# Performance work log

Measured on AMD Instinct MI355X. Metric: run time of the kernel, lower is better.

The kernel has to match this reference:

```python
import jax, jax.numpy as jnp
from jax import lax
import numpy as np


D_MODEL = 1024
BATCH = 16
SEQ = 256
DEPTH = 4
DEC_BATCH = 2
DEC_SEQ = 4096
PAST_LEN = 512

GRID_W = 64
GROUP_W = 256
D_MIX = 4 * GROUP_W
HEAD_DIM = 64
A_HEADS = 4
CHUNK = 128
C_Q_HEADS = 4
C_KV_HEADS = 2
C_GROUPS = C_Q_HEADS // C_KV_HEADS
WINDOW = 128
QBLK = 128
D_HEADS = 4
WIN_R = 8
WIN_C = 16
CONV_W = 3
ROPE_BASE = 10000.0
EPS = 1e-6
NEG = -1e30
SPLIT_SIZES = (GROUP_W, GROUP_W, GROUP_W,
               GROUP_W, GROUP_W, GROUP_W, GROUP_W,
               C_Q_HEADS * HEAD_DIM, C_KV_HEADS * HEAD_DIM, C_KV_HEADS * HEAD_DIM, GROUP_W,
               D_HEADS * HEAD_DIM, D_HEADS * HEAD_DIM, D_HEADS * HEAD_DIM, GROUP_W)
D_IN = 7 * GROUP_W + (C_Q_HEADS + 2 * C_KV_HEADS) * HEAD_DIM + GROUP_W + 3 * D_HEADS * HEAD_DIM + GROUP_W


def rmsnorm(x, g):
    xf = x.astype(jnp.float32)
    y = xf * lax.rsqrt(jnp.mean(xf * xf, axis=-1, keepdims=True) + EPS)
    return (y * g.astype(jnp.float32)).astype(x.dtype)


def modulate(x, cond, g, w_mod, b_mod):
    mod = jax.nn.silu(cond) @ w_mod + b_mod
    shift, scale, gate = jnp.split(mod[:, None, :], 3, axis=-1)
    return rmsnorm(x, g) * (1 + scale) + shift, gate


def split_proj(p):
    idx = [int(i) for i in np.cumsum(SPLIT_SIZES)[:-1]]
    return jnp.split(p, idx, axis=-1)


def rope1d(x, pos):
    half = x.shape[-1] // 2
    freqs = ROPE_BASE ** (-jnp.arange(half, dtype=jnp.float32) / half)
    ang = pos.astype(jnp.float32)[:, None] * freqs
    cos = jnp.cos(ang)[:, None, :].astype(x.dtype)
    sin = jnp.sin(ang)[:, None, :].astype(x.dtype)
    x1, x2 = x[..., :half], x[..., half:]
    return jnp.concatenate([x1 * cos - x2 * sin, x1 * sin + x2 * cos], axis=-1)


def rope2d(x):
    t = jnp.arange(x.shape[1])
    half = x.shape[-1] // 2
    return jnp.concatenate([rope1d(x[..., :half], t // GRID_W),
                            rope1d(x[..., half:], t % GRID_W)], axis=-1)


def sink_softmax(s, sink):
    s = s.astype(jnp.float32)
    sink = sink.astype(jnp.float32)
    m = jnp.maximum(jnp.max(s, axis=-1, keepdims=True), sink)
    e = jnp.exp(s - m)
    return e / (jnp.sum(e, axis=-1, keepdims=True) + jnp.exp(sink - m))


def chunk_mlp(u, v, w_s, b_s):
    B, T, _ = v.shape
    n = T // CHUNK
    vh = v.reshape(B, n, CHUNK, A_HEADS, HEAD_DIM)
    vf = vh.astype(jnp.float32)
    vh = (vf * lax.rsqrt(jnp.mean(vf * vf, axis=-1, keepdims=True) + EPS)).astype(v.dtype)
    mixed = jnp.einsum('hpq,bnqhd->bnphd', w_s, vh) + b_s.T[None, None, :, :, None]
    return u * mixed.reshape(B, T, GROUP_W)


def short_conv(bg, cg, h, w_conv):
    xc = cg * h
    xp = jnp.pad(xc, ((0, 0), (1, 1), (0, 0)))
    y = w_conv[0] * xp[:, :-2] + w_conv[1] * xp[:, 1:-1] + w_conv[2] * xp[:, 2:]
    return bg * y


def dense_attn(q, k, v, sink):
    B, L, Hkv, G, dh = q.shape
    nb = L // QBLK
    scale = dh ** -0.5
    qb = jnp.moveaxis(q.reshape(B, nb, QBLK, Hkv, G, dh), 1, 0)

    def block(qi):
        s = jnp.einsum('bqhgd,bkhd->bhgqk', qi, k).astype(jnp.float32) * scale
        if sink is None:
            p = jax.nn.softmax(s, axis=-1)
        else:
            p = sink_softmax(s, sink.reshape(Hkv, G)[None, :, :, None, None])
        return jnp.einsum('bhgqk,bkhd->bqhgd', p.astype(v.dtype), v)

    o = lax.map(block, qb)
    return jnp.moveaxis(o, 0, 1).reshape(B, L, Hkv * G * dh)


def window_attn(q, k, v, kc, vc, sink):
    B, T, Hq, dh = q.shape
    nb = T // QBLK
    scale = dh ** -0.5
    qb = q.reshape(B, nb, QBLK, C_KV_HEADS, C_GROUPS, dh)
    pad = ((0, 0), (QBLK, QBLK), (0, 0), (0, 0))
    kp = jnp.pad(k, pad).reshape(B, nb + 2, QBLK, C_KV_HEADS, dh)
    vp = jnp.pad(v, pad).reshape(B, nb + 2, QBLK, C_KV_HEADS, dh)
    kw = jnp.concatenate([kp[:, :-2], kp[:, 1:-1], kp[:, 2:]], axis=2)
    vw = jnp.concatenate([vp[:, :-2], vp[:, 1:-1], vp[:, 2:]], axis=2)
    n = np.arange(nb)[:, None, None]
    p = np.arange(QBLK)[None, :, None]
    j = np.arange(3 * QBLK)[None, None, :]
    kpos = (n - 1) * QBLK + j
    qpos = n * QBLK + p
    mask = jnp.asarray((np.abs(kpos - qpos) <= WINDOW) & (kpos >= 0) & (kpos < T))
    s_loc = jnp.einsum('bnqhgd,bnjhd->bnhgqj', qb, kw).astype(jnp.float32) * scale
    s_loc = jnp.where(mask[None, :, None, None], s_loc, NEG)
    s_ctx = jnp.einsum('bnqhgd,blhd->bnhgql', qb, kc).astype(jnp.float32) * scale
    pr = sink_softmax(jnp.concatenate([s_loc, s_ctx], axis=-1),
                      sink.reshape(C_KV_HEADS, C_GROUPS)[None, None, :, :, None, None]).astype(v.dtype)
    p_loc, p_ctx = pr[..., :3 * QBLK], pr[..., 3 * QBLK:]
    o = (jnp.einsum('bnhgqj,bnjhd->bnqhgd', p_loc, vw)
         + jnp.einsum('bnhgql,blhd->bnqhgd', p_ctx, vc))
    return o.reshape(B, T, Hq * dh)


def neighbourhood_attn(q, k, v, kc, vc, rpb):
    B, T, H, dh = q.shape
    rows = T // GRID_W
    kr = min(WIN_R, rows)
    scale = dh ** -0.5
    qg = q.reshape(B, rows, GRID_W, H, dh)
    kg = k.reshape(B, rows, GRID_W, H, dh)
    vg = v.reshape(B, rows, GRID_W, H, dh)
    cols = np.arange(GRID_W)
    cstart = np.clip(cols - WIN_C // 2, 0, GRID_W - WIN_C)
    col_idx = cstart[:, None] + np.arange(WIN_C)
    dc = col_idx - cols[:, None] + (WIN_C - 1)
    rpb_c = rpb[:, :, dc]

    def one_row(r):
        rs = jnp.clip(r - kr // 2, 0, rows - kr)
        ridx = rs + jnp.arange(kr)
        k_nb = jnp.take(kg, ridx, axis=1)[:, :, col_idx]
        v_nb = jnp.take(vg, ridx, axis=1)[:, :, col_idx]
        qr = lax.dynamic_index_in_dim(qg, r, axis=1, keepdims=False)
        s_loc = jnp.einsum('bchd,brcwhd->bhcrw', qr, k_nb).astype(jnp.float32) * scale
        bias = jnp.transpose(jnp.take(rpb_c, ridx - r + (WIN_R - 1), axis=1), (0, 2, 1, 3))
        s_loc = s_loc + bias[None].astype(jnp.float32)
        s_ctx = jnp.einsum('bchd,blhd->bhcl', qr, kc).astype(jnp.float32) * scale
        s = jnp.concatenate([s_loc.reshape(B, H, GRID_W, kr * WIN_C), s_ctx], axis=-1)
        pr = jax.nn.softmax(s, axis=-1).astype(v.dtype)
        p_loc = pr[..., :kr * WIN_C].reshape(B, H, GRID_W, kr, WIN_C)
        p_ctx = pr[..., kr * WIN_C:]
        return (jnp.einsum('bhcrw,brcwhd->bchd', p_loc, v_nb)
                + jnp.einsum('bhcl,blhd->bchd', p_ctx, vc))

    o = lax.map(one_row, jnp.arange(rows))
    return jnp.moveaxis(o, 0, 1).reshape(B, T, H * dh)


def project(x, cond, g, w_mod, b_mod, w_in):
    h, gate = modulate(x, cond, g, w_mod, b_mod)
    return split_proj(h @ w_in), gate


def branches_ab(parts, w_s, b_s, w_conv):
    au, av, az, bb, bc, bh, bz = parts
    ya = chunk_mlp(au, av, w_s, b_s) * jax.nn.silu(az)
    yb = short_conv(bb, bc, bh, w_conv) * jax.nn.silu(bz)
    return ya, yb


def context_layer(x, c_ctx, g, w_mod, b_mod, w_in, w_out, w_s, b_s, w_conv, sink):
    B, L, _ = x.shape
    parts, gate = project(x, c_ctx[None, :], g, w_mod, b_mod, w_in)
    ya, yb = branches_ab(parts[:7], w_s, b_s, w_conv)
    cq, ck, cv, cz, dq, dk, dv, dz = parts[7:]
    ck = ck.reshape(B, L, C_KV_HEADS, HEAD_DIM)
    cv = cv.reshape(B, L, C_KV_HEADS, HEAD_DIM)
    dk = dk.reshape(B, L, D_HEADS, HEAD_DIM)
    dv = dv.reshape(B, L, D_HEADS, HEAD_DIM)
    yc = dense_attn(cq.reshape(B, L, C_KV_HEADS, C_GROUPS, HEAD_DIM), ck, cv, sink) * jax.nn.silu(cz)
    yd = dense_attn(dq.reshape(B, L, D_HEADS, 1, HEAD_DIM), dk, dv, None) * jax.nn.silu(dz)
    y = jnp.concatenate([ya, yb, yc, yd], axis=-1) @ w_out
    return x + gate * y, ck, cv, dk, dv


def latent_layer(x, c, kc, vc, kd, vd, g, w_mod, b_mod, w_in, w_out, w_s, b_s, w_conv, sink, rpb):
    B, T, _ = x.shape
    parts, gate = project(x, c, g, w_mod, b_mod, w_in)
    ya, yb = branches_ab(parts[:7], w_s, b_s, w_conv)
    cq, ck, cv, cz, dq, dk, dv, dz = parts[7:]
    cq = rope2d(cq.reshape(B, T, C_Q_HEADS, HEAD_DIM))
    ck = rope2d(ck.reshape(B, T, C_KV_HEADS, HEAD_DIM))
    cv = cv.reshape(B, T, C_KV_HEADS, HEAD_DIM)
    yc = window_attn(cq, ck, cv, kc, vc, sink) * jax.nn.silu(cz)
    yd = neighbourhood_attn(dq.reshape(B, T, D_HEADS, HEAD_DIM), dk.reshape(B, T, D_HEADS, HEAD_DIM),
                            dv.reshape(B, T, D_HEADS, HEAD_DIM), kd, vd, rpb) * jax.nn.silu(dz)
    y = jnp.concatenate([ya, yb, yc, yd], axis=-1) @ w_out
    return x + gate * y


def setup_inputs(seed: int = 0) -> dict:
    key = jax.random.key(seed)
    ks = jax.random.split(key, 20)
    nrm = jax.random.normal
    f32 = jnp.float32
    return {
        'x_prompt': nrm(ks[0], (BATCH, SEQ, D_MODEL), f32),
        'x_sample': nrm(ks[1], (DEC_BATCH, DEC_SEQ, D_MODEL), f32),
        'cache_c_k': nrm(ks[2], (DEC_BATCH, DEPTH, PAST_LEN, C_KV_HEADS, HEAD_DIM), f32),
        'cache_c_v': nrm(ks[3], (DEC_BATCH, DEPTH, PAST_LEN, C_KV_HEADS, HEAD_DIM), f32),
        'cache_d_k': nrm(ks[4], (DEC_BATCH, DEPTH, PAST_LEN, D_HEADS, HEAD_DIM), f32),
        'cache_d_v': nrm(ks[5], (DEC_BATCH, DEPTH, PAST_LEN, D_HEADS, HEAD_DIM), f32),
        'c': nrm(ks[6], (DEC_BATCH, D_MODEL), f32),
        'c_ctx': nrm(ks[7], (D_MODEL,), f32),
        'norm_g': 1.0 + 0.02 * nrm(ks[8], (DEPTH, D_MODEL), f32),
        'w_mod': 0.5 * D_MODEL ** -0.5 * nrm(ks[9], (DEPTH, D_MODEL, 3 * D_MODEL), f32),
        'b_mod': 0.02 * nrm(ks[10], (DEPTH, 3 * D_MODEL), f32),
        'w_in': D_MODEL ** -0.5 * nrm(ks[11], (DEPTH, D_MODEL, D_IN), f32),
        'w_out': D_MIX ** -0.5 * nrm(ks[12], (DEPTH, D_MIX, D_MODEL), f32),
        'w_s': CHUNK ** -0.5 * nrm(ks[13], (DEPTH, A_HEADS, CHUNK, CHUNK), f32),
        'b_s': 1.0 + 0.02 * nrm(ks[14], (DEPTH, A_HEADS, CHUNK), f32),
        'w_conv': CONV_W ** -0.5 * nrm(ks[15], (DEPTH, CONV_W, GROUP_W), f32),
        'sink': 0.5 * nrm(ks[16], (DEPTH, C_Q_HEADS), f32),
        'rpb': 0.1 * nrm(ks[17], (DEPTH, D_HEADS, 2 * WIN_R - 1, 2 * WIN_C - 1), f32),
        'final_g': 1.0 + 0.02 * nrm(ks[18], (D_MODEL,), f32),
    }


def reference(x_prompt, x_sample, cache_c_k, cache_c_v, cache_d_k, cache_d_v, c, c_ctx,
              norm_g, w_mod, b_mod, w_in, w_out, w_s, b_s, w_conv, sink, rpb, final_g):
    xp = x_prompt
    xs = x_sample
    ck_list, cv_list, dk_list, dv_list = [], [], [], []
    for l in range(DEPTH):
        xp, ck, cv, dk, dv = context_layer(xp, c_ctx, norm_g[l], w_mod[l], b_mod[l], w_in[l], w_out[l],
                                           w_s[l], b_s[l], w_conv[l], sink[l])
        ck_list.append(ck)
        cv_list.append(cv)
        dk_list.append(dk)
        dv_list.append(dv)
# ... rest of the reference not shown
```

## Files before the change

### kernel.hip

```cpp
#include <hip/hip_runtime.h>
#include <hip/hip_cooperative_groups.h>
#include <cstdio>
#include <cstdint>
namespace cg = cooperative_groups;
namespace pg8 {
#define PG8_LAS __attribute__((address_space(3)))
#define GAS __attribute__((address_space(1)))
typedef unsigned short bf16_t;
typedef short bf16x8 __attribute__((ext_vector_type(8)));
typedef float f32x4 __attribute__((ext_vector_type(4)));
typedef unsigned u32x4 __attribute__((ext_vector_type(4)));
constexpr int BM = 256, BK = 64, HALF = 128, HTB = HALF * BK * 2  , STAGE_BYTES = 8 * HTB, NXCD = 8, WGM = 8;

__host__ __device__ __forceinline__ int lds_byte(int r, int c) { const int st = (r >> 4) * 2 + (c >> 5), rr = r & 15, cc = c & 31, ob = rr * 64 + cc * 2; return st * 1024 + (ob ^ (((ob >> 9) & 1) << 5)); }
__host__ __device__ __forceinline__ void stage_rc(int b, int& R, int& C) { const int st = b / 1024, sb = b % 1024, swz = sb ^ (((sb >> 9) & 1) << 5); R = (st >> 1) * 16 + swz / 64; C = (st & 1) * 32 + (swz % 64) / 2; }
__host__ __device__ __forceinline__ int perm32(int rho) { const int n = rho >> 4, i = rho & 15; return 8 * (i >> 2) + 4 * n + (i & 3); }

struct Unit { int pm, pn; };
struct Gemm { const bf16_t* A; const bf16_t* Bt; int M, N, K; };

struct StaticOrder {
    int nM, nN, nwg, G, c;
    __host__ __device__ void init(int M, int N, int G_, int c_) { nM = M / BM; nN = N / BM; nwg = nM * nN; G = G_; c = c_; }
    __host__ __device__ bool next(int i, Unit& u) const {
// ... 216 lines not shown
            PG8_WAIT_V(6); PG8_BAR; PG8_MMA(1, 1, At, B1); PG8_BAR;
            }
        }
        if constexpr (ALIGN_EPI) { if (wr == 0) PG8_BAR; }
        if constexpr (!Epi::AFTER_DRAIN) { E(acc, cur, wr, wc, fr, fq); S.done(cur); }
        if (!has_next) break;
#pragma unroll
        for (int a = 0; a < 2; ++a)
#pragma unroll
            for (int b = 0; b < 2; ++b)
#pragma unroll
                for (int m = 0; m < 4; ++m)
#pragma unroll
                    for (int n = 0; n < 2; ++n) acc[a][b][m][n] = (f32x4){0.f, 0.f, 0.f, 0.f};
        cur = nxt; cA = nA; cB = nB; ++ui;
        if constexpr (ALIGN_EPI) { if (wr == 1) PG8_BAR; }
    }
    PG8_WAIT_V(0);
    if constexpr (!ALIGN_EPI) { if (wr == 0) PG8_BAR; }
    PG8_BAR;
    if constexpr (Epi::AFTER_DRAIN) { E.fused(acc, cur, wr, wc, fr, fq, lds, wid, lane); S.done(cur); }
#undef PG8_SA
#undef PG8_SB
#undef PG8_STAGE
#undef PG8_LDA
#undef PG8_LDB
#undef PG8_MMA
#undef PG8_WAIT_V
#undef PG8_WAIT_L
#undef PG8_BAR
#undef PG8_SCHED
}
}
#define LAS __attribute__((address_space(3)))
typedef unsigned short bf16;
typedef unsigned v4u __attribute__((ext_vector_type(4)));
typedef unsigned v2u __attribute__((ext_vector_type(2)));
typedef float f32x4 __attribute__((ext_vector_type(4)));
typedef float f32x16 __attribute__((ext_vector_type(16)));
typedef short bf16x8 __attribute__((ext_vector_type(8)));
typedef short s16x4 __attribute__((ext_vector_type(4)));

constexpr int NTOK = 12288, DM = 1024, DIN = 3584, NLAYER = 4;
constexpr size_t MiB = 1u << 20;
constexpr size_t WS_WIN = 0, WS_WOUT = 28 * MiB, WS_MOD = 36 * MiB, WS_H = 37 * MiB, WS_P = 61 * MiB, WS_Y = 145 * MiB, WS_X = 169 * MiB,
                 WS_VTC = 217 * MiB, WS_VTD = 220 * MiB, WS_CKC = 226 * MiB, WS_CVTC = 227 * MiB, WS_CKD = 228 * MiB, WS_CVTD = 230 * MiB, WS_END = 232 * MiB;
constexpr int LDS_BYTES = 147456;
constexpr float LOG2E = 1.4426950408889634f;
constexpr float SC2 = 0.125f * 1.4426950408889634f;

struct Params { const float* in[19]; float* out; unsigned char* ws; };

__device__ __forceinline__ float bf2f(unsigned short b) { return __uint_as_float((unsigned)b << 16); }
__device__ __forceinline__ float bflo(unsigned w) { return __uint_as_float(w << 16); }
__device__ __forceinline__ float bfhi(unsigned w) { return __uint_as_float(w & 0xffff0000u); }
__device__ __forceinline__ unsigned pk2(float lo, float hi) { return pg8::cvt_pk_bf16(lo, hi); }
__device__ __forceinline__ float silu(float v) { return v / (1.f + __expf(-v)); }
__device__ __forceinline__ float wave_sum(float v) {
#pragma unroll
    for (int o = 1; o < 64; o <<= 1) v += __shfl_xor(v, o);
    return v;
}
__device__ __forceinline__ int opq_v(int x) { asm volatile("" : "+v"(x)); return x; }
__device__ __forceinline__ int opq_s(int x) { asm volatile("" : "+s"(x)); return x; }
template <class T> __device__ __forceinline__ T* opq_p(T* x) { asm volatile("" : "+s"(x)); return x; }
#define LDS_WAIT() asm volatile("s_waitcnt lgkmcnt(0)" ::: "memory")
#define MFMA32(a, b, c) __builtin_amdgcn_mfma_f32_32x32x16_bf16((a), (b), (c), 0, 0, 0)

__device__ __forceinline__ void transpose_item(const float* W, int K, int N, bf16* WT, LAS float* scr, int item, int lane) {
    const int nblk = N / 32, kb = item / nblk, nb = item % nblk, k0 = 64 * kb, n0 = 32 * nb;
#pragma unroll 8
    for (int i = 0; i < 32; ++i) { const int kk = 2 * i + (lane >> 5); scr[kk * 33 + (lane & 31)] = ((const GAS float*)W)[(size_t)(k0 + kk) * N + n0 + (lane & 31)]; }
    LDS_WAIT(); asm volatile("" ::: "memory");
    const int c = lane & 7;
#pragma unroll
    for (int j = 0; j < 4; ++j) { const int n = (lane >> 3) + 8 * j; const LAS float* s = scr + (8 * c) * 33 + n;
        v4u o; o.x = pk2(s[0 * 33], s[1 * 33]); o.y = pk2(s[2 * 33], s[3 * 33]); o.z = pk2(s[4 * 33], s[5 * 33]); o.w = pk2(s[6 * 33], s[7 * 33]);
        *(GAS v4u*)(WT + (size_t)(n0 + n) * K + k0 + 8 * c) = o; }
    LDS_WAIT(); asm volatile("" ::: "memory");
}

__device__ __forceinline__ void prep_phase(const Params& p, LAS unsigned char* lds) {
    const int tid = threadIdx.x, lane = tid & 63, wave = tid >> 6;
    const GAS float* c_lat = (const GAS float*)p.in[6]; const GAS float* c_ctx = (const GAS float*)p.in[7]; const GAS float* w_mod = (const GAS float*)p.in[9]; const GAS float* b_mod = (const GAS float*)p.in[10];
    GAS float* MOD = (GAS float*)(p.ws + WS_MOD);
    LAS float* sc = (LAS float*)lds;
    LAS float* red = sc + 3072;
    if ((int)blockIdx.x < 192) {
        for (int i = tid; i < 3072; i += 512) { const int cnd = i >> 10, k = i & 1023; const float v = cnd == 0 ? c_ctx[k] : c_lat[(cnd - 1) * 1024 + k]; sc[i] = silu(v); }
        __syncthreads();
        for (int it = blockIdx.x; it < 192; it += gridDim.x) {
            const int l = it / 48, n0 = (it % 48) * 64;
            const GAS float* W = w_mod + (size_t)l * 1024 * 3072 + n0 + lane;
            float a0 = 0.f, a1 = 0.f, a2 = 0.f;
            const int k0 = wave * 128;
#pragma unroll 8
            for (int k = 0; k < 128; ++k) { const float w = W[(size_t)(k0 + k) * 3072]; a0 += sc[k0 + k] * w; a1 += sc[1024 + k0 + k] * w; a2 += sc[2048 + k0 + k] * w; }
            red[(wave * 3 + 0) * 64 + lane] = a0; red[(wave * 3 + 1) * 64 + lane] = a1; red[(wave * 3 + 2) * 64 + lane] = a2;
            __syncthreads();
            if (tid < 192) { const int cnd = tid >> 6; float s = b_mod[l * 3072 + n0 + lane];
#pragma unroll
                for (int w = 0; w < 8; ++w) s += red[(w * 3 + cnd) * 64 + lane];
                MOD[(l * 3 + cnd) * 3072 + n0 + lane] = s; }
            __syncthreads();
        }
    }
    {
        LAS float* scr = (LAS float*)(lds + 20480 + wave * 8448);
        const int gw = blockIdx.x * 8 + wave, NGW = gridDim.x * 8;
        bf16* WinT = (bf16*)(p.ws + WS_WIN); bf16* WoutT = (bf16*)(p.ws + WS_WOUT);
        constexpr int I_IN = 16 * 112, I_OUT = 16 * 32, NITEMS = NLAYER * (I_IN + I_OUT);
        const bool balT = gridDim.x == 256;
        const int bx_ = blockIdx.x;
        const int first_ = balT ? (bx_ < 192 ? gw * 4 : 6144 + (gw - 1536) * 6) : gw, cnt_ = balT ? (bx_ < 192 ? 4 : 6) : (NITEMS - gw + NGW - 1) / NGW, step_ = balT ? 1 : NGW;
        for (int k_ = 0; k_ < cnt_; ++k_) {
            const int it = first_ + k_ * step_;
            const int l = it / (I_IN + I_OUT), r = it % (I_IN + I_OUT);
            if (r < I_IN) transpose_item(p.in[11] + (size_t)l * DM * DIN, DM, DIN, WinT + (size_t)l * DIN * DM, scr, r, lane);
            else transpose_item(p.in[12] + (size_t)l * DM * DM, DM, DM, WoutT + (size_t)l * DM * DM, scr, r - I_IN, lane);
        }
    }
    {
        const int gt = blockIdx.x * 512 + tid, NGT = gridDim.x * 512;
        for (int pass = 0; pass < 2; ++pass) {
            const int Hh = pass == 0 ? 2 : 4;
            const float* ck = p.in[pass == 0 ? 2 : 4]; const float* cv = p.in[pass == 0 ? 3 : 5];
            bf16* KO = (bf16*)(p.ws + (pass == 0 ? WS_CKC : WS_CKD)); bf16* VO = (bf16*)(p.ws + (pass == 0 ? WS_CVTC : WS_CVTD));
            const int nk = 8 * 512 * Hh * 8;
            for (int i = gt; i < nk; i += NGT) {
                const int d8 = i & 7, h = (i >> 3) % Hh, key = ((i >> 3) / Hh) & 511, bl = ((i >> 3) / Hh) >> 9;
                const float* s = ck + ((size_t)(bl * 512 + key) * Hh + h) * 64 + d8 * 8;
                const f32x4 a = *(const GAS f32x4*)s, b = *(const GAS f32x4*)(s + 4);
                v4u o; o.x = pk2(a[0], a[1]); o.y = pk2(a[2], a[3]); o.z = pk2(b[0], b[1]); o.w = pk2(b[2], b[3]);
                *(GAS v4u*)(KO + ((size_t)(bl * Hh + h) * 512 + key) * 64 + d8 * 8) = o;
            }
            const int nv = 8 * Hh * 64 * 64;
            for (int i = gt; i < nv; i += NGT) {
                const int d = i & 63, k8 = (i >> 6) & 63, h = (i >> 12) % Hh, bl = (i >> 12) / Hh;
                const GAS float* s = (const GAS float*)(cv + ((size_t)(bl * 512 + k8 * 8) * Hh + h) * 64 + d);
                float v[8];
#pragma unroll
                for (int e = 0; e < 8; ++e) v[e] = s[(size_t)e * Hh * 64];
                v4u o; o.x = pk2(v[0], v[1]); o.y = pk2(v[2], v[3]); o.z = pk2(v[4], v[5]); o.w = pk2(v[6], v[7]);
                *(GAS v4u*)(VO + ((size_t)(bl * Hh + h) * 64 + d) * 512 + k8 * 8) = o;
            }
        }
    }
}

template <bool FINAL>
__device__ __forceinline__ void norm_phase(const float* xc, const float* xl, const float* g, const float* mod, bf16* H, float* out) {
    const int tid_ = opq_v(threadIdx.x), bid_ = opq_s(blockIdx.x);
    const int lane = tid_ & 63, gw = bid_ * 8 + (tid_ >> 6), NGW = gridDim.x * 8;
    for (int row = gw; row < NTOK; row += NGW) {
        const float* xr = row < 4096 ? xc + (size_t)row * DM : xl + (size_t)(row - 4096) * DM;
        const int cond = row < 4096 ? 0 : 1 + ((row - 4096) >> 12);
        f32x4 v[4]; float s = 0.f;
#pragma unroll
        for (int j = 0; j < 4; ++j) { v[j] = *(const GAS f32x4*)(xr + 4 * (lane + 64 * j)); s += (v[j][0] * v[j][0] + v[j][1] * v[j][1]) + (v[j][2] * v[j][2] + v[j][3] * v[j][3]); }
        s = wave_sum(s);
        const float rstd = rsqrtf(s * (1.f / DM) + 1e-6f);
#pragma unroll
        for (int j = 0; j < 4; ++j) {
            const int col = 4 * (lane + 64 * j);
            const f32x4 gg = *(const GAS f32x4*)(g + col);
            f32x4 y = v[j] * rstd * gg;
            if (FINAL) { *(GAS f32x4*)(out + (size_t)row * DM + col) = y; }
            else {
                const f32x4 sh = *(const GAS f32x4*)(mod + cond * 3072 + col), scl = *(const GAS f32x4*)(mod + cond * 3072 + 1024 + col);
                y = y * (1.f + scl) + sh;
                v2u o; o.x = pk2(y[0], y[1]); o.y = pk2(y[2], y[3]);
                *(GAS v2u*)(H + (size_t)row * DM + col) = o;
            }
        }
    }
}

struct MaskNone { __device__ __forceinline__ float operator()(float s, int) const { return s * SC2; } };
struct MaskWin { int k0, qpos;
    __device__ __forceinline__ float operator()(float s, int kr) const { const int d = k0 + kr - qpos; return (d <= 128 && d >= -128) ? s * SC2 : -1e30f; } };
struct MaskNb { int kc0, qc, cs; const LAS float* rp;
    __device__ __forceinline__ float operator()(float s, int kr) const { const int kc = kc0 + kr; const bool ok = kc >= cs && kc < cs + 16; const int bi = ok ? kc - qc + 15 : 0; const float bv = rp[bi]; return ok ? s * SC2 + bv : -1e30f; } };

template <class MF>
__device__ __forceinline__ void attn_block(const bf16* krow, const bf16* vt, int vts, const bf16x8 (&qf)[4], f32x16& o0, f32x16& o1, float& m, float& l, const MF& mf, int hh) {
    bf16x8 kf[4];
#pragma unroll
    for (int ks = 0; ks < 4; ++ks) kf[ks] = *(const GAS bf16x8*)(krow + ks * 16 + hh * 8);
    s16x4 va[2][2][2];
#pragma unroll
    for (int dt = 0; dt < 2; ++dt)
#pragma unroll
        for (int s2 = 0; s2 < 2; ++s2) {
            const bf16* vp = vt + (size_t)dt * 32 * vts + 16 * s2 + 4 * hh;
            va[dt][s2][0] = *(const GAS s16x4*)vp; va[dt][s2][1] = *(const GAS s16x4*)(vp + 8);
        }
    f32x16 s;
#pragma unroll
    for (int i = 0; i < 16; ++i) s[i] = 0.f;
#pragma unroll
    for (int ks = 0; ks < 4; ++ks) s = MFMA32(kf[ks], qf[ks], s);
    float mx = -3e38f;
#pragma unroll
    for (int i = 0; i < 16; ++i) { const float t = mf(s[i], (i & 3) + 8 * (i >> 2) + 4 * hh); s[i] = t; mx = fmaxf(mx, t); }
    mx = fmaxf(mx, __shfl_xor(mx, 32));
    const float mn = fmaxf(m, mx);
    const float alpha = __builtin_amdgcn_exp2f(m - mn);
    float rs = 0.f;
#pragma unroll
    for (int i = 0; i < 16; ++i) { s[i] = __builtin_amdgcn_exp2f(s[i] - mn); rs += s[i]; }
    rs += __shfl_xor(rs, 32);
    l = l * alpha + rs; m = mn;
#pragma unroll
    for (int i = 0; i < 16; ++i) { o0[i] *= alpha; o1[i] *= alpha; }
#pragma unroll
    for (int s2 = 0; s2 < 2; ++s2) {
        v4u pw; pw.x = pk2(s[8 * s2 + 0], s[8 * s2 + 1]); pw.y = pk2(s[8 * s2 + 2], s[8 * s2 + 3]); pw.z = pk2(s[8 * s2 + 4], s[8 * s2 + 5]); pw.w = pk2(s[8 * s2 + 6], s[8 * s2 + 7]);
        const bf16x8 pb = __builtin_bit_cast(bf16x8, pw);
        const bf16x8 a0 = __builtin_shufflevector(va[0][s2][0], va[0][s2][1], 0, 1, 2, 3, 4, 5, 6, 7);
        const bf16x8 a1 = __builtin_shufflevector(va[1][s2][0], va[1][s2][1], 0, 1, 2, 3, 4, 5, 6, 7);
        o0 = MFMA32(a0, pb, o0);
        o1 = MFMA32(a1, pb, o1);
    }
}
__device__ __forceinline__ void attn_block_lds(const LAS bf16* Kt, const LAS bf16* Vt, const bf16x8 (&qf)[4], f32x16& o0, f32x16& o1, float& m, float& l,
                                               int xbase, int lo, int hi, const LAS float* rp, int boff, int hh, int l31, int vs = 72) {
    const int krow = (l31 & 19) | ((l31 & 4) << 1) | ((l31 & 8) >> 1);
    bf16x8 kf[4];
#pragma unroll
    for (int ks = 0; ks < 4; ++ks) kf[ks] = *(const LAS bf16x8*)(Kt + krow * 72 + ks * 16 + hh * 8);
    bf16x8 vf[2][2];
#pragma unroll
    for (int dt = 0; dt < 2; ++dt)
#pragma unroll
        for (int s2 = 0; s2 < 2; ++s2) vf[dt][s2] = *(const LAS bf16x8*)(Vt + (dt * 32 + l31) * vs + 16 * s2 + 8 * hh);
    f32x16 s;
#pragma unroll
    for (int i = 0; i < 16; ++i) s[i] = 0.f;
#pragma unroll
    for (int ks = 0; ks < 4; ++ks) s = MFMA32(kf[ks], qf[ks], s);
    float mx = -3e38f;
    if (rp != nullptr) {
#pragma unroll
        for (int i = 0; i < 16; ++i) { const int x = xbase + (i & 3) + 4 * ((i >> 2) & 1) + 8 * hh + 16 * (i >> 3); const bool ok = x >= lo && x <= hi;
            const float bv = rp[ok ? x + boff : 0]; const float t = ok ? s[i] * SC2 + bv : -1e30f; s[i] = t; mx = fmaxf(mx, t); }
    } else {
#pragma unroll
        for (int i = 0; i < 16; ++i) { const int x = xbase + (i & 3) + 4 * ((i >> 2) & 1) + 8 * hh + 16 * (i >> 3); const bool ok = x >= lo && x <= hi;
            const float t = ok ? s[i] * SC2 : -1e30f; s[i] = t; mx = fmaxf(mx, t); }
    }
    mx = fmaxf(mx, __shfl_xor(mx, 32));
    const float mn = fmaxf(m, mx);
    const float alpha = __builtin_amdgcn_exp2f(m - mn);
    float rs = 0.f;
#pragma unroll
    for (int i = 0; i < 16; ++i) { s[i] = __builtin_amdgcn_exp2f(s[i] - mn); rs += s[i]; }
    rs += __shfl_xor(rs, 32);
    l = l * alpha + rs; m = mn;
#pragma unroll
    for (int i = 0; i < 16; ++i) { o0[i] *= alpha; o1[i] *= alpha; }
#pragma unroll
    for (int s2 = 0; s2 < 2; ++s2) {
        v4u pw; pw.x = pk2(s[8 * s2 + 0], s[8 * s2 + 1]); pw.y = pk2(s[8 * s2 + 2], s[8 * s2 + 3]); pw.z = pk2(s[8 * s2 + 4], s[8 * s2 + 5]); pw.w = pk2(s[8 * s2 + 6], s[8 * s2 + 7]);
        const bf16x8 pb = __builtin_bit_cast(bf16x8, pw);
        o0 = MFMA32(vf[0][s2], pb, o0);
        o1 = MFMA32(vf[1][s2], pb, o1);
    }
}
__device__ __forceinline__ void attn_store(const f32x16& o0, const f32x16& o1, float l, const bf16* zrow, bf16* yrow, int hh) {
    const float inv = 1.f / l;
#pragma unroll
    for (int dt = 0; dt < 2; ++dt)
#pragma unroll
        for (int g = 0; g < 4; ++g) {
            const int d = dt * 32 + 8 * g + 4 * hh;
            const v2u zz = *(const GAS v2u*)(zrow + d);
            float y[4];
#pragma unroll
            for (int e = 0; e < 4; ++e) { const float ov = (dt == 0 ? o0[4 * g + e] : o1[4 * g + e]) * inv; const float z = (e & 1) ? bfhi(e < 2 ? zz.x : zz.y) : bflo(e < 2 ? zz.x : zz.y); y[e] = ov * silu(z); }
            v2u w; w.x = pk2(y[0], y[1]); w.y = pk2(y[2], y[3]);
            *(GAS v2u*)(yrow + d) = w;
        }
}
__device__ __forceinline__ void load_q(bf16x8 (&qf)[4], const bf16* qrow, int hh) {
#pragma unroll
    for (int ks = 0; ks < 4; ++ks) qf[ks] = *(const GAS bf16x8*)(qrow + ks * 16 + hh * 8);
}

__device__ __forceinline__ void mixer_phase(const Params& p, int layer, LAS unsigned char* lds) {
    const int tid = opq_v(threadIdx.x), lane = tid & 63, wave = tid >> 6, hh = lane >> 5, l31 = lane & 31;
    const int bid = opq_s(bid);
    unsigned char* ws = opq_p(p.ws);
    const bf16* P = (const bf16*)(ws + WS_P); bf16* Y = (bf16*)(ws + WS_Y);
    const bf16* VTC = (const bf16*)(ws + WS_VTC); const bf16* VTD = (const bf16*)(ws + WS_VTD);
    const bf16* CKC = (const bf16*)(ws + WS_CKC); const bf16* CVTC = (const bf16*)(ws + WS_CVTC);
    const bf16* CKD = (const bf16*)(ws + WS_CKD); const bf16* CVTD = (const bf16*)(ws + WS_CVTD);
    LAS float* rpb_s = (LAS float*)lds;
    LAS bf16* vT = (LAS bf16*)(lds + 8192);
    { const GAS float* rpb = (const GAS float*)(opq_p(p.in[17]) + layer * 1860); for (int i = tid; i < 1860; i += 512) rpb_s[i] = rpb[i] * LOG2E; }
    __syncthreads();

    {
        const float* w_s = opq_p(p.in[13]) + (size_t)layer * 4 * 128 * 128; const GAS float* b_s = (const GAS float*)(opq_p(p.in[14]) + layer * 4 * 128);
        const bool balA = gridDim.x == 256;
        const int nA = balA ? (bid < 128 ? 3 : 0) : (384 - bid + (int)gridDim.x - 1) / (int)gridDim.x;
        for (int kA = 0; kA < nA; ++kA) {
            const int it = balA ? bid * 3 + kA : bid + kA * (int)gridDim.x;
            const int n = it >> 2, h = it & 3, row0 = n * 128;
            {
                const int q = tid >> 2, dq = (tid & 3) * 16;
                const bf16* src = P + (size_t)(row0 + q) * DIN + 256 + h * 64 + dq;
                const v4u a = *(const GAS v4u*)src, b = *(const GAS v4u*)(src + 8);
                float v[16];
                v[0] = bflo(a.x); v[1] = bfhi(a.x); v[2] = bflo(a.y); v[3] = bfhi(a.y); v[4] = bflo(a.z); v[5] = bfhi(a.z); v[6] = bflo(a.w); v[7] = bfhi(a.w);
                v[8] = bflo(b.x); v[9] = bfhi(b.x); v[10] = bflo(b.y); v[11] = bfhi(b.y); v[12] = bflo(b.z); v[13] = bfhi(b.z); v[14] = bflo(b.w); v[15] = bfhi(b.w);
                float ss = 0.f;
#pragma unroll
                for (int e = 0; e < 16; ++e) ss += v[e] * v[e];
                ss += __shfl_xor(ss, 1); ss += __shfl_xor(ss, 2);
                const float scl = rsqrtf(ss * (1.f / 64.f) + 1e-6f);
#pragma unroll
                for (int e = 0; e < 16; e += 2) { const unsigned w = pk2(v[e] * scl, v[e + 1] * scl); vT[(dq + e) * 136 + q] = (bf16)(w & 0xffff); vT[(dq + e + 1) * 136 + q] = (bf16)(w >> 16); }
            }
            __syncthreads();
            const int dt = wave & 1, pt = wave >> 1;
            f32x16 acc;
#pragma unroll
            for (int i = 0; i < 16; ++i) acc[i] = 0.f;
            const float* wrow = w_s + ((size_t)h * 128 + pt * 32 + l31) * 128 + hh * 8;
#pragma unroll
            for (int ks = 0; ks < 8; ++ks) {
                const bf16x8 A = *(const LAS bf16x8*)(vT + (dt * 32 + l31) * 136 + ks * 16 + hh * 8);
                const f32x4 w0 = *(const GAS f32x4*)(wrow + ks * 16), w1 = *(const GAS f32x4*)(wrow + ks * 16 + 4);
                v4u bw; bw.x = pk2(w0[0], w0[1]); bw.y = pk2(w0[2], w0[3]); bw.z = pk2(w1[0], w1[1]); bw.w = pk2(w1[2], w1[3]);
                acc = MFMA32(A, __builtin_bit_cast(bf16x8, bw), acc);
            }
            const int pp = pt * 32 + l31, row = row0 + pp;
            const float bias = b_s[h * 128 + pp];
#pragma unroll
            for (int g = 0; g < 4; ++g) {
                const int d = dt * 32 + 8 * g + 4 * hh;
                const v2u uu = *(const GAS v2u*)(P + (size_t)row * DIN + h * 64 + d), zz = *(const GAS v2u*)(P + (size_t)row * DIN + 512 + h * 64 + d);
                const float y0 = bflo(uu.x) * (acc[4 * g + 0] + bias) * silu(bflo(zz.x)), y1 = bfhi(uu.x) * (acc[4 * g + 1] + bias) * silu(bfhi(zz.x));
                const float y2 = bflo(uu.y) * (acc[4 * g + 2] + bias) * silu(bflo(zz.y)), y3 = bfhi(uu.y) * (acc[4 * g + 3] + bias) * silu(bfhi(zz.y));
                v2u w; w.x = pk2(y0, y1); w.y = pk2(y2, y3);
                *(GAS v2u*)(Y + (size_t)row * DM + h * 64 + d) = w;
            }
            __syncthreads();
        }
    }
    {
        const GAS float* wc = (const GAS float*)(opq_p(p.in[15]) + layer * 768);
        const bool balB = gridDim.x == 256;
        const int gt = bid * 512 + tid, NGT = balB ? 128 * 512 : (int)gridDim.x * 512;
        for (int idx = (balB && bid >= 128) ? NTOK * 32 : gt; idx < NTOK * 32; idx += NGT) {
            const int row = idx >> 5, c8 = (idx & 31) * 8;
            const int t = row < 4096 ? (row & 255) : ((row - 4096) & 4095), L = row < 4096 ? 256 : 4096;
            const bf16* pr = P + (size_t)row * DIN;
            const v4u bb = *(const GAS v4u*)(pr + 768 + c8), zz = *(const GAS v4u*)(pr + 1536 + c8);
            const v4u c1 = *(const GAS v4u*)(pr + 1024 + c8), h1 = *(const GAS v4u*)(pr + 1280 + c8);
            v4u c0 = {0u, 0u, 0u, 0u}, h0 = c0, c2 = c0, h2 = c0;
            if (t > 0) { c0 = *(const GAS v4u*)(pr - DIN + 1024 + c8); h0 = *(const GAS v4u*)(pr - DIN + 1280 + c8); }
            if (t < L - 1) { c2 = *(const GAS v4u*)(pr + DIN + 1024 + c8); h2 = *(const GAS v4u*)(pr + DIN + 1280 + c8); }
            unsigned ow[4];
#pragma unroll
            for (int e = 0; e < 4; ++e) {
                const unsigned wb = e == 0 ? bb.x : e == 1 ? bb.y : e == 2 ? bb.z : bb.w, wz = e == 0 ? zz.x : e == 1 ? zz.y : e == 2 ? zz.z : zz.w;
                const unsigned wc0 = e == 0 ? c0.x : e == 1 ? c0.y : e == 2 ? c0.z : c0.w, wh0 = e == 0 ? h0.x : e == 1 ? h0.y : e == 2 ? h0.z : h0.w;
                const unsigned wc1 = e == 0 ? c1.x : e == 1 ? c1.y : e == 2 ? c1.z : c1.w, wh1 = e == 0 ? h1.x : e == 1 ? h1.y : e == 2 ? h1.z : h1.w;
                const unsigned wc2 = e == 0 ? c2.x : e == 1 ? c2.y : e == 2 ? c2.z : c2.w, wh2 = e == 0 ? h2.x : e == 1 ? h2.y : e == 2 ? h2.z : h2.w;
                const int ch = c8 + 2 * e;
                const float ylo = bflo(wb) * (wc[ch] * (bflo(wc0) * bflo(wh0)) + wc[256 + ch] * (bflo(wc1) * bflo(wh1)) + wc[512 + ch] * (bflo(wc2) * bflo(wh2))) * silu(bflo(wz));
                const float yhi = bfhi(wb) * (wc[ch + 1] * (bfhi(wc0) * bfhi(wh0)) + wc[256 + ch + 1] * (bfhi(wc1) * bfhi(wh1)) + wc[512 + ch + 1] * (bfhi(wc2) * bfhi(wh2))) * silu(bfhi(wz));
                ow[e] = pk2(ylo, yhi);
            }
            v4u o; o.x = ow[0]; o.y = ow[1]; o.z = ow[2]; o.w = ow[3];
            *(GAS v4u*)(Y + (size_t)row * DM + 256 + c8) = o;
        }
    }
    const bool ctx_lds = gridDim.x == 256;
    if (ctx_lds && bid < 128) {
        const int it = bid, h8 = it & 7, b = it >> 3, h = h8 & 3; const bool isC = h8 < 4;
        const int row0 = b * 256, qrow = row0 + wave * 32 + l31;
        LAS bf16* const Kb = (LAS bf16*)(lds + 32768);
        LAS bf16* const Vb = Kb + 256 * 72;
        const int kcol = isC ? 2048 + (h >> 1) * 64 : 2816 + h * 64;
        const bf16* const vt0 = isC ? VTC + ((size_t)((b * 2 + (h >> 1)) * 64)) * 256 : VTD + ((size_t)((b * 4 + h) * 64)) * 256;
#pragma unroll
        for (int j = 0; j < 4; ++j) {
            const int c = tid + 512 * j;
            const v4u kv = *(const GAS v4u*)(P + (size_t)(row0 + (c >> 3)) * DIN + kcol + (c & 7) * 8);
            const v4u vv = *(const GAS v4u*)(vt0 + (size_t)(c >> 5) * 256 + (c & 31) * 8);
            *(LAS v4u*)(Kb + (c >> 3) * 72 + (c & 7) * 8) = kv;
            *(LAS v4u*)(Vb + (c >> 5) * 264 + (c & 31) * 8) = vv;
        }
        bf16x8 qf[4];
        load_q(qf, P + (size_t)qrow * DIN + (isC ? 1792 : 2560) + h * 64, hh);
        f32x16 o0, o1;
#pragma unroll
        for (int i = 0; i < 16; ++i) { o0[i] = 0.f; o1[i] = 0.f; }
        const GAS float* sinkp0 = (const GAS float*)(opq_p(p.in[16]) + layer * 4);
        float m = isC ? sinkp0[h] * LOG2E : -1e30f, l = isC ? 1.f : 0.f;
        __syncthreads();
#pragma unroll 1
        for (int kb = 0; kb < 8; ++kb)
            attn_block_lds(Kb + kb * 32 * 72, Vb + kb * 32, qf, o0, o1, m, l, 0, -(1 << 30), 1 << 30, nullptr, 0, hh, l31, 264);
        attn_store(o0, o1, l, P + (size_t)qrow * DIN + (isC ? 2304 : 3328) + h * 64, Y + (size_t)qrow * DM + (isC ? 512 : 768) + h * 64, hh);
        __syncthreads();
    }
    const int gw = bid * 8 + wave, NGW = gridDim.x * 8;
    const GAS float* sinkp = (const GAS float*)(opq_p(p.in[16]) + layer * 4);
    for (int it = gw; it < 2048; it += NGW) {
        f32x16 o0, o1;
#pragma unroll
        for (int i = 0; i < 16; ++i) { o0[i] = 0.f; o1[i] = 0.f; }
        bf16x8 qf[4];
        if (it < 1024) {
            const int jlo = it & 7, g = (it >> 3) & 1, jhi = (it >> 4) & 15, kvh = (it >> 8) & 1, b = it >> 9;
            const int hq = kvh * 2 + g, j = jhi * 8 + jlo, qpos0 = j * 32, rowbase = 4096 + b * 4096, qrow = rowbase + qpos0 + l31;
            load_q(qf, P + (size_t)qrow * DIN + 1792 + hq * 64, hh);
            float m = sinkp[hq] * LOG2E, l = 1.f;
            const size_t cb = (size_t)((b * 4 + layer) * 2 + kvh);
            for (int kb = 0; kb < 16; ++kb)
                attn_block(CKC + (cb * 512 + kb * 32 + l31) * 64, CVTC + (cb * 64 + l31) * 512 + kb * 32, 512, qf, o0, o1, m, l, MaskNone(), hh);
            for (int i = 0; i < 9; ++i) {
                const int k0 = qpos0 - 128 + 32 * i;
                if (k0 < 0 || k0 >= 4096) continue;
                MaskWin mw; mw.k0 = k0; mw.qpos = qpos0 + l31;
                attn_block(P + (size_t)(rowbase + k0 + l31) * DIN + 2048 + kvh * 64, VTC + pg8::VTC_LAT + ((size_t)((b * 2 + kvh) * 64 + l31)) * 4096 + k0, 4096, qf, o0, o1, m, l, mw, hh);
            }
            attn_store(o0, o1, l, P + (size_t)qrow * DIN + 2304 + hq * 64, Y + (size_t)qrow * DM + 512 + hq * 64, hh);
        } else {
            const int i2 = it - 1024, ch = i2 & 1, r = (i2 >> 1) & 63, h = (i2 >> 7) & 3, b = i2 >> 9;
            const int qc = ch * 32 + l31, rowbase = 4096 + b * 4096, qrow = rowbase + r * 64 + qc;
            load_q(qf, P + (size_t)qrow * DIN + 2560 + h * 64, hh);
            float m = -1e30f, l = 0.f;
            const size_t cb = (size_t)((b * 4 + layer) * 4 + h);
            for (int kb = 0; kb < 16; ++kb)
                attn_block(CKD + (cb * 512 + kb * 32 + l31) * 64, CVTD + (cb * 64 + l31) * 512 + kb * 32, 512, qf, o0, o1, m, l, MaskNone(), hh);
            const int rs = min(max(r - 4, 0), 56);
            const int cs = min(max(qc - 8, 0), 48);
            for (int i = 0; i < 16; ++i) {
                const int kr = rs + (i >> 1), kc0 = (i & 1) * 32, t0 = kr * 64 + kc0;
                MaskNb mb; mb.kc0 = kc0; mb.qc = qc; mb.cs = cs; mb.rp = rpb_s + h * 465 + (kr - r + 7) * 31;
                attn_block(P + (size_t)(rowbase + t0 + l31) * DIN + 2816 + h * 64, VTD + pg8::VTD_LAT + ((size_t)((b * 4 + h) * 64 + l31)) * 4096 + t0, 4096, qf, o0, o1, m, l, mb, hh);
            }
            attn_store(o0, o1, l, P + (size_t)qrow * DIN + 3328 + h * 64, Y + (size_t)qrow * DM + 768 + h * 64, hh);
        }
    }
    if (!ctx_lds)
    for (int it = gw; it < 1024; it += NGW) {
        const int qb = it & 7, h8 = (it >> 3) & 7, b = it >> 6;
        const bool isC = h8 < 4; const int h = h8 & 3;
        const int row0 = b * 256, qrow = row0 + qb * 32 + l31;
        f32x16 o0, o1;
#pragma unroll
        for (int i = 0; i < 16; ++i) { o0[i] = 0.f; o1[i] = 0.f; }
        bf16x8 qf[4];
        load_q(qf, P + (size_t)qrow * DIN + (isC ? 1792 : 2560) + h * 64, hh);
        float m = isC ? sinkp[h] * LOG2E : -1e30f, l = isC ? 1.f : 0.f;
        const int kcol = isC ? 2048 + (h >> 1) * 64 : 2816 + h * 64;
        const bf16* vtb = isC ? VTC + ((size_t)((b * 2 + (h >> 1)) * 64 + l31)) * 256 : VTD + ((size_t)((b * 4 + h) * 64 + l31)) * 256;
        for (int kb = 0; kb < 8; ++kb)
            attn_block(P + (size_t)(row0 + kb * 32 + l31) * DIN + kcol, vtb + kb * 32, 256, qf, o0, o1, m, l, MaskNone(), hh);
        attn_store(o0, o1, l, P + (size_t)qrow * DIN + (isC ? 2304 : 3328) + h * 64, Y + (size_t)qrow * DM + (isC ? 512 : 768) + h * 64, hh);
    }
}

#define GRID_SYNC() do { asm volatile("s_waitcnt vmcnt(0) lgkmcnt(0)" ::: "memory"); grid.sync(); if (threadIdx.x < 64) asm volatile("buffer_inv sc1\n\ts_waitcnt vmcnt(0)" ::: "memory"); __syncthreads(); } while (0)
__global__ void __launch_bounds__(512, 2) hybrid_fwd(Params p) {
    extern __shared__ __attribute__((aligned(16))) unsigned char lds_raw[];
    LAS unsigned char* lds = (LAS unsigned char*)lds_raw;
    cg::grid_group grid = cg::this_grid();

    prep_phase(p, lds);
    GRID_SYNC();
#pragma unroll 1
    for (int layer = 0; layer < NLAYER; ++layer) {
        unsigned char* ws = opq_p(p.ws);
        float* MOD = (float*)(ws + WS_MOD);
        bf16* H = (bf16*)(ws + WS_H); bf16* P = (bf16*)(ws + WS_P); bf16* Y = (bf16*)(ws + WS_Y); float* X = (float*)(ws + WS_X);
        bf16* WinT = (bf16*)(ws + WS_WIN); bf16* WoutT = (bf16*)(ws + WS_WOUT);
        const float* xc = layer == 0 ? opq_p(p.in[0]) : X;
        const float* xl = layer == 0 ? opq_p(p.in[1]) : X + (size_t)4096 * DM;
        norm_phase<false>(xc, xl, opq_p(p.in[8]) + layer * DM, MOD + layer * 9216, H, nullptr);
        GRID_SYNC();
        {
            pg8::Gemm g{H, WinT + (size_t)layer * DIN * DM, NTOK, DIN, DM}; pg8::StaticOrder S; S.init(NTOK, DIN, (int)gridDim.x, opq_s(blockIdx.x));
            pg8::EpiProj E{P, opq_p(p.out), (bf16*)(ws + WS_VTC), (bf16*)(ws + WS_VTD), layer};
            pg8::gemm_phase<pg8::EpiProj, pg8::StaticOrder, true, true>(lds, g, S, E);
        }
        GRID_SYNC();
        mixer_phase(p, layer, lds);
        GRID_SYNC();
        {
            pg8::Gemm g{Y, WoutT + (size_t)layer * DM * DM, NTOK, DM, DM}; pg8::StaticOrder S; S.init(NTOK, DM, (int)gridDim.x, opq_s(blockIdx.x));
            pg8::EpiOut E{xc, X, MOD + layer * 9216 + 2048, xl};
            pg8::gemm_phase<pg8::EpiOut, pg8::StaticOrder, true, true>(lds, g, S, E);
        }
        GRID_SYNC();
    }
    { float* X = (float*)(p.ws + WS_X); norm_phase<true>(X, X + (size_t)4096 * DM, p.in[18], nullptr, nullptr, p.out); }
}

extern "C" void kernel_launch(void* const* d_in, const int* in_sizes, int n_in, void* d_out, int out_size, void* d_ws, size_t ws_size, hipStream_t stream) {
    static int grid = 0;
    if (grid == 0) {
        if (n_in != 19 || ws_size < WS_END) { fprintf(stderr, "kernel_launch: unexpected inputs (n_in %d, ws %zu)\n", n_in, ws_size); grid = -1; return; }
        int dev = 0, cus = 0, per_cu = 0;
        hipGetDevice(&dev);
        hipDeviceGetAttribute(&cus, hipDeviceAttributeMultiprocessorCount, dev);
        if (hipFuncSetAttribute((const void*)hybrid_fwd, hipFuncAttributeMaxDynamicSharedMemorySize, LDS_BYTES) != hipSuccess) { fprintf(stderr, "kernel_launch: hipFuncSetAttribute failed\n"); grid = -1; return; }
        if (hipOccupancyMaxActiveBlocksPerMultiprocessor(&per_cu, (const void*)hybrid_fwd, 512, LDS_BYTES) != hipSuccess || per_cu < 1) { fprintf(stderr, "kernel_launch: occupancy query says %d\n", per_cu); per_cu = 1; (void)hipGetLastError(); }
        if (per_cu > 1) per_cu = 1;
        grid = cus * per_cu;
    }
    if (grid < 0) return;
    Params p{};
    for (int i = 0; i < 19; ++i) p.in[i] = (const float*)d_in[i];
    p.out = (float*)d_out; p.ws = (unsigned char*)d_ws;
    void* args[] = {&p};
    hipError_t e = hipLaunchCooperativeKernel((const void*)hybrid_fwd, dim3(grid), dim3(512), args, LDS_BYTES, stream);
    if (e != hipSuccess) fprintf(stderr, "cooperative launch failed: %s (grid %d)\n", hipGetErrorString(e), grid);
}
```

Baseline: 1.711 ms.

## Stage mixer-C latent attention K/V through LDS per block and simplify A/B scheduling

Adds a block-level path for mixer C latent queries. 128 blocks each handle 256 query rows of one head, and all eight waves share context and windowed latent K/V tiles staged into LDS, replacing per-wave global-memory attention. The existing per-wave loop skips those items when ctx_lds is set. It also removes the special 256-block load balancing for mixers A and B in favour of plain grid-stride loops, which may shift the work balance. The LDS path adds block-wide syncs and concentrates this work on 128 blocks.

```diff
diff --git a/kernel.hip b/kernel.hip
--- a/kernel.hip
+++ b/kernel.hip
@@ -542,10 +542,7 @@
 
     {
         const float* w_s = opq_p(p.in[13]) + (size_t)layer * 4 * 128 * 128; const GAS float* b_s = (const GAS float*)(opq_p(p.in[14]) + layer * 4 * 128);
-        const bool balA = gridDim.x == 256;
-        const int nA = balA ? (bid < 128 ? 3 : 0) : (384 - bid + (int)gridDim.x - 1) / (int)gridDim.x;
-        for (int kA = 0; kA < nA; ++kA) {
-            const int it = balA ? bid * 3 + kA : bid + kA * (int)gridDim.x;
+        for (int it = bid; it < 384; it += gridDim.x) {
             const int n = it >> 2, h = it & 3, row0 = n * 128;
             {
                 const int q = tid >> 2, dq = (tid & 3) * 16;
@@ -591,9 +588,8 @@
     }
     {
         const GAS float* wc = (const GAS float*)(opq_p(p.in[15]) + layer * 768);
-        const bool balB = gridDim.x == 256;
-        const int gt = bid * 512 + tid, NGT = balB ? 128 * 512 : (int)gridDim.x * 512;
-        for (int idx = (balB && bid >= 128) ? NTOK * 32 : gt; idx < NTOK * 32; idx += NGT) {
+        const int gt = bid * 512 + tid, NGT = gridDim.x * 512;
+        for (int idx = gt; idx < NTOK * 32; idx += NGT) {
             const int row = idx >> 5, c8 = (idx & 31) * 8;
             const int t = row < 4096 ? (row & 255) : ((row - 4096) & 4095), L = row < 4096 ? 256 : 4096;
             const bf16* pr = P + (size_t)row * DIN;
@@ -648,9 +644,49 @@
         attn_store(o0, o1, l, P + (size_t)qrow * DIN + (isC ? 2304 : 3328) + h * 64, Y + (size_t)qrow * DM + (isC ? 512 : 768) + h * 64, hh);
         __syncthreads();
     }
+    if (ctx_lds && bid < 128) {
+        const int j8 = bid & 15, hq = (bid >> 4) & 3, b = bid >> 6, kvh = hq >> 1, q0 = j8 * 256;
+        const int rowbase = 4096 + b * 4096, qpos0 = q0 + wave * 32, qpos = qpos0 + l31, qrow = rowbase + qpos;
+        LAS bf16* const Kb = (LAS bf16*)(lds + 32768);
+        LAS bf16* const Vb = Kb + 128 * 72;
+        const size_t cb = (size_t)((b * 4 + layer) * 2 + kvh);
+        const bf16* const kc = CKC + cb * 512 * 64; const bf16* const vc = CVTC + cb * 64 * 512;
+        const bf16* const kl = P + (size_t)rowbase * DIN + 2048 + kvh * 64; const bf16* const vl = VTC + pg8::VTC_LAT + ((size_t)((b * 2 + kvh) * 64)) * 4096;
+        const int lstart = max(q0 - 128, 0), lend = min(q0 + 384, 4096), nsteps = 4 + (lend - lstart) / 128;
+        bf16x8 qf[4];
+        load_q(qf, P + (size_t)qrow * DIN + 1792 + hq * 64, hh);
+        f32x16 o0, o1;
+#pragma unroll
+        for (int i = 0; i < 16; ++i) { o0[i] = 0.f; o1[i] = 0.f; }
+        const GAS float* sinkp1 = (const GAS float*)(opq_p(p.in[16]) + layer * 4);
+        float m = sinkp1[hq] * LOG2E, l = 1.f;
+#pragma unroll 1
+        for (int s_ = 0; s_ < nsteps; ++s_) {
+            const bool isctx = s_ < 4;
+            const int t0 = isctx ? s_ * 128 : lstart + (s_ - 4) * 128;
+#pragma unroll
+            for (int j = 0; j < 2; ++j) {
+                const int c = tid + 512 * j, key = c >> 3, kch = c & 7, d = c >> 4, vch = c & 15;
+                const v4u kv = *(const GAS v4u*)(isctx ? kc + (size_t)(t0 + key) * 64 + kch * 8 : kl + (size_t)(t0 + key) * DIN + kch * 8);
+                const v4u vv = *(const GAS v4u*)(isctx ? vc + (size_t)d * 512 + t0 + vch * 8 : vl + (size_t)d * 4096 + t0 + vch * 8);
+                *(LAS v4u*)(Kb + key * 72 + kch * 8) = kv;
+                *(LAS v4u*)(Vb + d * 136 + vch * 8) = vv;
+            }
+            __syncthreads();
+#pragma unroll 1
+            for (int q4 = 0; q4 < 4; ++q4) {
+                const int kb0 = t0 + q4 * 32;
+                if (isctx) attn_block_lds(Kb + q4 * 32 * 72, Vb + q4 * 32, qf, o0, o1, m, l, 0, -(1 << 30), 1 << 30, nullptr, 0, hh, l31, 136);
+                else if (kb0 + 31 >= qpos0 - 128 && kb0 <= qpos0 + 159) attn_block_lds(Kb + q4 * 32 * 72, Vb + q4 * 32, qf, o0, o1, m, l, kb0, qpos - 128, qpos + 128, nullptr, 0, hh, l31, 136);
+            }
+            __syncthreads();
+        }
+        attn_store(o0, o1, l, P + (size_t)qrow * DIN + 2304 + hq * 64, Y + (size_t)qrow * DM + 512 + hq * 64, hh);
+    }
     const int gw = bid * 8 + wave, NGW = gridDim.x * 8;
     const GAS float* sinkp = (const GAS float*)(opq_p(p.in[16]) + layer * 4);
     for (int it = gw; it < 2048; it += NGW) {
+        if (ctx_lds && it < 1024) continue;
         f32x16 o0, o1;
 #pragma unroll
         for (int i = 0; i < 16; ++i) { o0[i] = 0.f; o1[i] = 0.f; }
```

Measured after the change: 1.690 ms. No clear change (-1.2%).
